# Performance work log

Hardware: AMD Instinct MI355X
Metric: run time of the kernel (lower is better)

Reference implementation:

```python
import jax, jax.numpy as jnp
from jax import lax
import numpy as np

D_MODEL = 1024
BATCH = 4
SEQ = 4096
DEPTH = 4

HEAD_DIM = 64
GLA_WIDTH = 3 * D_MODEL // 8
HGRN_WIDTH = 3 * D_MODEL // 8
MLSTM_WIDTH = D_MODEL - GLA_WIDTH - HGRN_WIDTH
GLA_HEADS = GLA_WIDTH // HEAD_DIM
GLA_DK = HEAD_DIM // 2
GLA_GATE_RANK = 16
GLA_GATE_TAU = 16.0
HGRN_HEADS = HGRN_WIDTH // HEAD_DIM
HGRN_DK = HEAD_DIM
MLSTM_HEADS = MLSTM_WIDTH // HEAD_DIM
MLSTM_CONV = 4
D_FF = 4 * D_MODEL
CHUNK = 64
EPS = 1e-6
IN_SPLITS = (GLA_HEADS * GLA_DK, GLA_HEADS * GLA_DK, GLA_WIDTH, GLA_GATE_RANK, GLA_WIDTH,
             HGRN_HEADS * HGRN_DK, HGRN_HEADS * HGRN_DK, HGRN_WIDTH, HGRN_WIDTH,
             2 * MLSTM_WIDTH, MLSTM_WIDTH, MLSTM_HEADS, MLSTM_HEADS, MLSTM_WIDTH)
D_IN = sum(IN_SPLITS)
IN_OFFSETS = tuple(int(o) for o in np.cumsum(IN_SPLITS)[:-1])


def _rms(x):
    xf = x.astype(jnp.float32)
    return xf * lax.rsqrt(jnp.mean(xf * xf, axis=-1, keepdims=True) + EPS)


def modulated_rmsnorm(x, gain, shift, scale):
    y = _rms(x) * gain.astype(jnp.float32)
    y = y * (1.0 + scale[:, None]) + shift[:, None]
    return y.astype(x.dtype)


def split_heads(t, n_heads):
    return t.reshape(t.shape[:-1] + (n_heads, -1))


def head_rmsnorm(o, gain):
    return o * lax.rsqrt(jnp.mean(o * o, axis=-1, keepdims=True) + EPS) * gain.astype(jnp.float32)


def head_layernorm(h, gain):
    mu = jnp.mean(h, axis=-1, keepdims=True)
    hc = h - mu
    var = jnp.mean(hc * hc, axis=-1, keepdims=True)
    return hc * lax.rsqrt(var + EPS) * gain.astype(jnp.float32).reshape(h.shape[-2:])


def to_chunks(t):
    b, s = t.shape[:2]
    return jnp.moveaxis(t.reshape((b, s // CHUNK, CHUNK) + t.shape[2:]), 1, 0)


def gated_linear_attention(q, k, v, log_g):
    B, S, H, K = q.shape
    V = v.shape[-1]
    causal = jnp.tril(jnp.ones((CHUNK, CHUNK), bool))[None, :, :, None, None]

    def step(state, inp):
        qc, kc, vc, gc = inp
        b = jnp.cumsum(gc, axis=1)
        decay = jnp.exp(jnp.where(causal, b[:, :, None] - b[:, None, :], -jnp.inf))
        scores = jnp.einsum('bihk,bjhk,bijhk->bhij', qc, kc, decay)
        o = (jnp.einsum('bhij,bjhv->bihv', scores, vc)
             + jnp.einsum('bihk,bhkv->bihv', qc * jnp.exp(b), state))
        b_last = b[:, -1]
        state = (jnp.exp(b_last)[..., None] * state
                 + jnp.einsum('bjhk,bjhv->bhkv', kc * jnp.exp(b_last[:, None] - b), vc))
        return state, o

    f32 = jnp.float32
    xs = (to_chunks(q.astype(f32)), to_chunks(k.astype(f32)),
          to_chunks(v.astype(f32)), to_chunks(log_g.astype(f32)))
    _, o = lax.scan(step, jnp.zeros((B, H, K, V), f32), xs)
    return jnp.moveaxis(o, 0, 1).reshape(B, S, H, V)


def mlstm_chunkwise(q, k, v, log_i, log_f):
    B, S, H, Dh = q.shape
    N = S // CHUNK

    def blk(t):
        return jnp.moveaxis(t.reshape((B, N, CHUNK) + t.shape[2:]), 3, 1)

    q, k, v, log_i, log_f = blk(q), blk(k), blk(v), blk(log_i), blk(log_f)
    b = jnp.cumsum(log_f, axis=-1)
    causal = jnp.tril(jnp.ones((CHUNK, CHUNK), bool))
    log_w = jnp.where(causal, b[..., :, None] - b[..., None, :] + log_i[..., None, :], -jnp.inf)
    m_intra = jnp.max(log_w, axis=-1)
    b_last = b[..., -1]
    w_state = b_last[..., None] - b + log_i
    m_local = jnp.max(w_state, axis=-1)
    p_state = jnp.exp(w_state - m_local[..., None])
    u = jnp.einsum('bhnc,bhncd,bhnce->bhnde', p_state, k, v)
    nu = jnp.einsum('bhnc,bhncd->bhnd', p_state, k)

    def step(carry, inp):
        c_st, n_st, m = carry
        a_n, ml_n, u_n, nu_n = inp
        m_new = jnp.maximum(a_n + m, ml_n)
        s_old = jnp.exp(a_n + m - m_new)
        s_loc = jnp.exp(ml_n - m_new)
        c_new = s_old[..., None, None] * c_st + s_loc[..., None, None] * u_n
        n_new = s_old[..., None] * n_st + s_loc[..., None] * nu_n
        return (c_new, n_new, m_new), (c_st, n_st, m)

    f32 = jnp.float32
    init = (jnp.zeros((B, H, Dh, Dh), f32), jnp.zeros((B, H, Dh), f32), jnp.zeros((B, H), f32))
    xs = (jnp.moveaxis(b_last, 2, 0), jnp.moveaxis(m_local, 2, 0),
          jnp.moveaxis(u, 2, 0), jnp.moveaxis(nu, 2, 0))
    _, (c_prev, n_prev, m_prev) = lax.scan(step, init, xs)
    c_prev = jnp.moveaxis(c_prev, 0, 2)
    n_prev = jnp.moveaxis(n_prev, 0, 2)
    m_prev = jnp.moveaxis(m_prev, 0, 2)
    m_inter = b + m_prev[..., None]
    m_t = jnp.maximum(m_inter, m_intra)
    p = jnp.exp(log_w - m_t[..., None]) * jnp.einsum('bhnid,bhnjd->bhnij', q, k)
    s_inter = jnp.exp(m_inter - m_t)
    num = (jnp.einsum('bhnij,bhnje->bhnie', p, v)
           + s_inter[..., None] * jnp.einsum('bhnid,bhnde->bhnie', q, c_prev))
    den = jnp.sum(p, axis=-1) + s_inter * jnp.einsum('bhnid,bhnd->bhni', q, n_prev)
    h = num / jnp.maximum(jnp.abs(den), jnp.exp(-m_t))[..., None]
    return h.transpose(0, 2, 3, 1, 4).reshape(B, S, H, Dh)


def causal_depthwise_conv(x, w):
    return lax.conv_general_dilated(
        x, w[:, None, :].astype(x.dtype), window_strides=(1,), padding=[(MLSTM_CONV - 1, 0)],
        dimension_numbers=('NWC', 'WIO', 'NWC'), feature_group_count=x.shape[-1])


def gla_group(q, k, v, g_low, g_out, w_gate, b_gate, norm_gain):
    f32 = jnp.float32
    B, S, _ = q.shape
    q = split_heads(q.astype(f32), GLA_HEADS) * GLA_DK ** -0.5
    k = split_heads(k.astype(f32), GLA_HEADS)
    v = split_heads(v, GLA_HEADS)
    gate_logits = (g_low @ w_gate).astype(f32) + b_gate.astype(f32)
    log_g = split_heads(jax.nn.log_sigmoid(gate_logits) / GLA_GATE_TAU, GLA_HEADS)
    o = gated_linear_attention(q, k, v, log_g)
    o = head_rmsnorm(o, norm_gain) * jax.nn.silu(split_heads(g_out.astype(f32), GLA_HEADS))
    return o.reshape(B, S, GLA_WIDTH)


def hgrn2_group(q, f, i, g_out, lower_bound, norm_gain):
    f32 = jnp.float32
    B, S, _ = q.shape
    lb = lower_bound.reshape(HGRN_HEADS, HGRN_DK)
    f = split_heads(f.astype(f32), HGRN_HEADS)
    log_f = jnp.logaddexp(jnp.log(lb), jnp.log1p(-lb) + jax.nn.log_sigmoid(f))
    k = (1.0 - lb) * jax.nn.sigmoid(-f)
    q = jax.nn.silu(split_heads(q.astype(f32), HGRN_HEADS))
    o = gated_linear_attention(q, k, split_heads(i, HGRN_HEADS), log_f)
    o = head_rmsnorm(o, norm_gain) * jax.nn.sigmoid(split_heads(g_out.astype(f32), HGRN_HEADS))
    return o.reshape(B, S, HGRN_WIDTH)


def mlstm_group(qk_pre, v, i_pre, f_pre, g_out, conv_w, gate_b, norm_gain):
    f32 = jnp.float32
    B, S, _ = v.shape
    qk = jax.nn.silu(causal_depthwise_conv(qk_pre, conv_w).astype(f32))
    q, k = jnp.split(qk, 2, axis=-1)
    q = split_heads(q, MLSTM_HEADS)
    k = split_heads(k, MLSTM_HEADS) * HEAD_DIM ** -0.5
    gate_b = gate_b.astype(f32)
    log_i = i_pre.astype(f32) + gate_b[:MLSTM_HEADS]
    log_f = jax.nn.log_sigmoid(f_pre.astype(f32) + gate_b[MLSTM_HEADS:])
    h = mlstm_chunkwise(q, k, split_heads(v.astype(f32), MLSTM_HEADS), log_i, log_f)
    h = head_layernorm(h, norm_gain) * jax.nn.sigmoid(split_heads(g_out.astype(f32), MLSTM_HEADS))
    return h.reshape(B, S, MLSTM_WIDTH)


def setup_inputs(seed: int = 0) -> dict:
    key = jax.random.key(seed)
    ks = jax.random.split(key, 22)
    f32 = jnp.float32

    def nrm(k, shape, std):
        return jax.random.normal(k, shape, f32) * std

    forget_bias = jnp.linspace(3.0, 6.0, MLSTM_HEADS, dtype=f32)[None, :] + nrm(ks[15], (DEPTH, MLSTM_HEADS), 0.1)
    return {
        'x': nrm(ks[0], (BATCH, SEQ, D_MODEL), 1.0),
        'c': nrm(ks[1], (BATCH, D_MODEL), 1.0),
        'w_ada': nrm(ks[2], (DEPTH, D_MODEL, 6 * D_MODEL), 0.5 * D_MODEL ** -0.5),
        'b_ada': nrm(ks[3], (DEPTH, 6 * D_MODEL), 0.02),
        'norm_mix': 1.0 + nrm(ks[4], (DEPTH, D_MODEL), 0.02),
        'norm_mlp': 1.0 + nrm(ks[5], (DEPTH, D_MODEL), 0.02),
        'w_in': nrm(ks[6], (DEPTH, D_MODEL, D_IN), D_MODEL ** -0.5),
        'gla_w_gate': nrm(ks[7], (DEPTH, GLA_GATE_RANK, GLA_HEADS * GLA_DK), GLA_GATE_RANK ** -0.5),
        'gla_b_gate': nrm(ks[8], (DEPTH, GLA_HEADS * GLA_DK), 0.1),
        'gla_norm': 1.0 + nrm(ks[9], (DEPTH, HEAD_DIM), 0.02),
        'hgrn_lb_logits': nrm(ks[10], (DEPTH, HGRN_HEADS * HGRN_DK), 0.1),
        'hgrn_norm': 1.0 + nrm(ks[11], (DEPTH, HEAD_DIM), 0.02),
        'mlstm_conv': nrm(ks[12], (DEPTH, MLSTM_CONV, 2 * MLSTM_WIDTH), MLSTM_CONV ** -0.5),
        'mlstm_gate_b': jnp.concatenate([nrm(ks[14], (DEPTH, MLSTM_HEADS), 0.1), forget_bias], axis=-1),
        'mlstm_norm': 1.0 + nrm(ks[16], (DEPTH, MLSTM_WIDTH), 0.02),
        'w_out': nrm(ks[17], (DEPTH, D_MODEL, D_MODEL), D_MODEL ** -0.5),
        'w_ff1': nrm(ks[18], (DEPTH, D_MODEL, D_FF), D_MODEL ** -0.5),
        'w_ff2': nrm(ks[19], (DEPTH, D_FF, D_MODEL), D_FF ** -0.5),
        'final_norm': 1.0 + nrm(ks[20], (D_MODEL,), 0.02),
    }


def reference(x, c, w_ada, b_ada, norm_mix, norm_mlp, w_in, gla_w_gate, gla_b_gate, gla_norm,
              hgrn_lb_logits, hgrn_norm, mlstm_conv, mlstm_gate_b, mlstm_norm, w_out, w_ff1, w_ff2,
              final_norm):
    f32 = jnp.float32
    cond = jax.nn.silu(c.astype(f32))
    lb_cum = jnp.cumsum(jax.nn.softmax(hgrn_lb_logits.astype(f32), axis=0), axis=0)
    lower_bounds = lb_cum - lb_cum[0]
    for l in range(DEPTH):
        mod = cond @ w_ada[l].astype(f32) + b_ada[l].astype(f32)
        shift1, scale1, gate1, shift2, scale2, gate2 = jnp.split(mod, 6, axis=-1)
        h = modulated_rmsnorm(x, norm_mix[l], shift1, scale1)
        z = h @ w_in[l]
        (gq, gk, gv, glow, gout, hq, hf, hi, hout,
         mqk, mv, mi, mf, mout) = jnp.split(z, IN_OFFSETS, axis=-1)
        mixed = jnp.concatenate([
            gla_group(gq, gk, gv, glow, gout, gla_w_gate[l], gla_b_gate[l], gla_norm[l]),
            hgrn2_group(hq, hf, hi, hout, lower_bounds[l], hgrn_norm[l]),
            mlstm_group(mqk, mv, mi, mf, mout, mlstm_conv[l], mlstm_gate_b[l], mlstm_norm[l]),
        ], axis=-1).astype(x.dtype)
        x = x + gate1[:, None].astype(x.dtype) * (mixed @ w_out[l])
        h = modulated_rmsnorm(x, norm_mlp[l], shift2, scale2)
        ff = jnp.square(jax.nn.relu(h @ w_ff1[l])) @ w_ff2[l]
        x = x + gate2[:, None].astype(x.dtype) * ff
    return (_rms(x) * final_norm.astype(f32)).astype(x.dtype)
```

## Files before the change

### kernel.hip

```cpp
#include <hip/hip_runtime.h>
#include <cstdint>
#include <cstdio>

namespace cfg {
constexpr int D = 1024, NB = 4, S = 4096, L = 4, M = NB * S, DIN = 3736, DFF = 4096, NIN = 4096  ;
constexpr int GQ = 0, GK = 192, GV = 384, GLOW = 768, GOUT = 784, HQ = 1168, HF = 1552, HI = 1936, HOUT = 2320,
              MQK = 2704, MV = 3216, MI = 3472, MF = 3476, MOUT = 3480;
constexpr float EPS = 1e-6f;
constexpr size_t MiB = 1u << 20;
constexpr size_t WS_CTL = 0, CTL_ZERO_BYTES = 1 * MiB;
constexpr size_t WS_MOD = 256 * 1024;
constexpr size_t WS_LB = 1 * MiB;
constexpr size_t WS_GMUL = 1 * MiB + 64 * 1024;
constexpr size_t WS_BIAS = 2 * MiB;
constexpr size_t WS_MG = 3 * MiB;
constexpr size_t WS_SSQ = 4 * MiB;
constexpr size_t WS_VEC = 5 * MiB;
constexpr size_t WS_W = 8 * MiB, W_LAYER = 26 * MiB;
constexpr size_t W_IN = 0, W_OUT = 8 * MiB, W_1 = 10 * MiB, W_2 = 18 * MiB;
constexpr size_t WS_XN = 112 * MiB;
constexpr size_t WS_MIX = 144 * MiB;
constexpr size_t WS_Z = 176 * MiB;
constexpr size_t WS_U = 304 * MiB;
constexpr size_t WS_END = 356 * MiB;
}
using namespace cfg;

#define GAS __attribute__((address_space(1)))
#define LAS __attribute__((address_space(3)))
typedef unsigned short bf16;
typedef unsigned v4u __attribute__((ext_vector_type(4)));
typedef unsigned v2u __attribute__((ext_vector_type(2)));
typedef float f32x4 __attribute__((ext_vector_type(4)));
typedef float f32x16 __attribute__((ext_vector_type(16)));
typedef short bf16x8 __attribute__((ext_vector_type(8)));
typedef GAS unsigned gu32;
#define RLX_AGENT __ATOMIC_RELAXED, __HIP_MEMORY_SCOPE_AGENT

__device__ __forceinline__ unsigned f2bf(float f) { unsigned u = __builtin_bit_cast(unsigned, f); return (u + 0x7fffu + ((u >> 16) & 1u)) >> 16; }
__device__ __forceinline__ unsigned pk2(float lo, float hi) { return f2bf(lo) | (f2bf(hi) << 16); }
__device__ __forceinline__ float bf2f(unsigned short h) { return __builtin_bit_cast(float, (unsigned)h << 16); }
__device__ __forceinline__ float sigmoidf_(float x) { return 1.f / (1.f + __expf(-x)); }
__device__ __forceinline__ float siluf_(float x) { return x * sigmoidf_(x); }
__device__ __forceinline__ float logsigmoidf_(float x) { return fminf(x, 0.f) - log1pf(__expf(-fabsf(x))); }
__device__ __forceinline__ float wave_sum(float v) {
#pragma unroll
    for (int o = 1; o < 64; o <<= 1) v += __shfl_xor(v, o);
    return v;
}
__host__ __device__ __forceinline__ int in_src(int np) {
    const int pn = np >> 8, tc = np & 255, bj = tc >> 7, wc = (tc >> 5) & 3, n = (tc >> 4) & 1, g = tc & 15;
    if (pn < 6) { const int gh = pn;
        if (wc < 2) { const int c = 16 * wc + g;
            if (bj == 0) return (n == 0 ? GQ : GK) + gh * 32 + c;
            if (n == 0) return -2 - (gh * 32 + c);
            if (gh == 0 && wc == 0 && g < 8) return (g < 4) ? MI + g : MF + (g - 4);
            return -1; }
        const int e = 32 * (wc - 2) + 16 * n + g; return (bj == 0 ? GV : GOUT) + gh * 64 + e; }
    if (pn < 12) { const int hh = pn - 6, c = 16 * wc + g; const int base = bj == 0 ? (n == 0 ? HQ : HF) : (n == 0 ? HI : HOUT); return base + hh * 64 + c; }
    const int mh = pn - 12, grp = tc >> 6, c = tc & 63;
    return (grp == 0 ? MQK : grp == 1 ? MQK + 256 : grp == 2 ? MV : MOUT) + mh * 64 + c;
}
namespace pg8 {
#define PG8_LAS __attribute__((address_space(3)))
typedef unsigned short bf16_t;
typedef short bf16x8 __attribute__((ext_vector_type(8)));
typedef float f32x4 __attribute__((ext_vector_type(4)));
typedef unsigned u32x4 __attribute__((ext_vector_type(4)));
constexpr int BM = 256, BK = 64, HALF = 128, HTB = HALF * BK * 2  , STAGE_BYTES = 8 * HTB, NXCD = 8, WGM = 8;

__host__ __device__ __forceinline__ int lds_byte(int r, int c) { const int st = (r >> 4) * 2 + (c >> 5), rr = r & 15, cc = c & 31, ob = rr * 64 + cc * 2; return st * 1024 + (ob ^ (((ob >> 9) & 1) << 5)); }
__host__ __device__ __forceinline__ void stage_rc(int b, int& R, int& C) { const int st = b / 1024, sb = b % 1024, swz = sb ^ (((sb >> 9) & 1) << 5); R = (st >> 1) * 16 + swz / 64; C = (st & 1) * 32 + (swz % 64) / 2; }
__host__ __device__ __forceinline__ int perm32(int rho) { const int n = rho >> 4, i = rho & 15; return 8 * (i >> 2) + 4 * n + (i & 3); }

struct Unit { int pm, pn; };
struct Gemm { const bf16_t* A; const bf16_t* Bt; int M, N, K; };

struct StaticOrder {
    int nM, nN, nwg, G, c;
    __host__ __device__ void init(int M, int N, int G_, int c_) { nM = M / BM; nN = N / BM; nwg = nM * nN; G = G_; c = c_; }
    __host__ __device__ bool next(int i, Unit& u) const {
        const long L = (long)i * G + c; if (L >= nwg) return false;
        int wgid = (int)L; { const int q = nwg / NXCD, r = nwg % NXCD, xcd = wgid % NXCD, off = wgid / NXCD; wgid = (xcd < r ? xcd * (q + 1) : r * (q + 1) + (xcd - r) * q) + off; }
        const int nig = WGM * nN, gid = wgid / nig, fm = gid * WGM, gsz = (nM - fm) < WGM ? (nM - fm) : WGM;
        u.pm = fm + ((wgid % nig) % gsz); u.pn = (wgid % nig) / gsz; return true;
    }
    __device__ __forceinline__ void a_ready(const Unit&) const {}
    __device__ __forceinline__ void done(const Unit&) const {}
};

typedef float f32x2 __attribute__((ext_vector_type(2)));
typedef unsigned u32x2 __attribute__((ext_vector_type(2)));
__device__ __forceinline__ unsigned cvt_pk_bf16(float lo, float hi) { typedef __bf16 bf16x2_t __attribute__((ext_vector_type(2))); f32x2 v = {lo, hi}; bf16x2_t b = __builtin_convertvector(v, bf16x2_t); return __builtin_bit_cast(unsigned, b); }
__device__ __forceinline__ float row_rstd(const float* ssq, int row, int fq) {
    const f32x4 p = *(const f32x4*)(ssq + (size_t)row * 16 + 4 * fq); float s = (p[0] + p[1]) + (p[2] + p[3]);
    s += __shfl_xor(s, 16); s += __shfl_xor(s, 32);
    return rsqrtf(s * (1.0f / 1024.0f) + 1e-6f);
}
struct EpiRes {
// ... 273 lines not shown
#define XCD_BAR_WORDS 3456
#define XB_SPIN_CAP (1u << 18)

__device__ __forceinline__ unsigned xb_ld(unsigned* p)              { return __hip_atomic_load(p, __ATOMIC_RELAXED, __HIP_MEMORY_SCOPE_AGENT); }
__device__ __forceinline__ unsigned xb_add(unsigned* p, unsigned v) { return __hip_atomic_fetch_add(p, v, __ATOMIC_RELAXED, __HIP_MEMORY_SCOPE_AGENT); }
__device__ __forceinline__ unsigned xb_xcc_id() { return (unsigned)__builtin_amdgcn_s_getreg((3 << 11) | 20) & 0xFu; }
#define XB_SPIN(cond, bar) do { unsigned _sp = 0; while (cond) { __builtin_amdgcn_s_sleep(1); \
    if ((++_sp & 255u) == 0u) { if (xb_ld(&(bar)[XB_TMO])) break; if (_sp > XB_SPIN_CAP) { atomicAdd(&(bar)[XB_TMO], 1u); break; } } } } while (0)

struct XcdBarrier {
    unsigned* bar; unsigned x;
    volatile LAS unsigned* st;
};

__device__ __forceinline__ XcdBarrier xcd_barrier_post(unsigned* bar, volatile LAS unsigned* st) {
    XcdBarrier b; b.bar = bar; b.x = xb_xcc_id(); b.st = st;
    if (threadIdx.x == 0) (void)xb_add(&bar[XB_XCNT(b.x)], 1u);
    return b;
}
__device__ __forceinline__ void xcd_barrier_complete(unsigned* bar, unsigned x, unsigned& nloc, unsigned& nx) {
    const unsigned G = gridDim.x * gridDim.y * gridDim.z;
    unsigned sum, cnt, mine, sp = 0u;
    for (;;) {
        sum = 0u; cnt = 0u; mine = 0u;
#pragma unroll
        for (unsigned j = 0; j < 16; ++j) { const unsigned c = xb_ld(&bar[XB_XCNT(j)]); sum += c; cnt += (c > 0u) ? 1u : 0u; mine = (j == x) ? c : mine; }
        if (sum == G) break;
        __builtin_amdgcn_s_sleep(1);
        if ((++sp & 255u) == 0u) { if (xb_ld(&bar[XB_TMO])) break; if (sp > XB_SPIN_CAP) { atomicAdd(&bar[XB_TMO], 1u); break; } }
    }
    nloc = mine > 0u ? mine : 1u; nx = cnt > 0u ? cnt : 1u;
}

__device__ __forceinline__ void xcd_barrier(const XcdBarrier& b) {
    asm volatile("s_waitcnt vmcnt(0)" ::: "memory");
    __syncthreads();
    if (threadIdx.x == 0) {
        unsigned* bar = b.bar;
        __builtin_amdgcn_s_waitcnt(0);
        unsigned nloc = b.st[0], nx = b.st[1];
        if (nloc == 0u) { xcd_barrier_complete(bar, b.x, nloc, nx); b.st[0] = nloc; b.st[1] = nx; }
        const unsigned old = xb_add(&bar[XB_XSUB(b.x)], 1u);
        const unsigned gen = old / nloc;
        if (old + 1u == (gen + 1u) * nloc) {
            __builtin_amdgcn_fence(__ATOMIC_RELEASE, "agent");
            asm volatile("s_waitcnt vmcnt(0)" ::: "memory");
            const unsigned og = xb_add(&bar[XB_TOP], 1u);
            const unsigned tg = og / nx;
            if (og + 1u == (tg + 1u) * nx) xb_add(&bar[XB_TOPGEN], 1u);
            else XB_SPIN(xb_ld(&bar[XB_TOPGEN]) == tg, bar);
            __builtin_amdgcn_fence(__ATOMIC_ACQUIRE, "agent");
            xb_add(&bar[XB_XGEN(b.x)], 1u);
            asm volatile("s_waitcnt vmcnt(0)" ::: "memory");
        } else {
            XB_SPIN(xb_ld(&bar[XB_XGEN(b.x)]) == gen, bar);
            __builtin_amdgcn_fence(__ATOMIC_ACQUIRE, "agent");
            asm volatile("s_waitcnt vmcnt(0)" ::: "memory");
        }
    }
    __syncthreads();
}
constexpr int NWAVES = 8;
constexpr int RING_BYTES = 131072, MISC_OFF = RING_BYTES + 320, LDS_BYTES = 147456;
#define LDS_WAIT() asm volatile("s_waitcnt lgkmcnt(0)" ::: "memory")
#define VM_WAIT() asm volatile("s_waitcnt vmcnt(0)" ::: "memory")

struct Args { const float* in[19]; float* out; unsigned char* ws; int ph_lo, ph_hi, li, pad; };
enum { I_X = 0, I_C, I_WADA, I_BADA, I_NMIX, I_NMLP, I_WIN, I_GWG, I_GBG, I_GNORM, I_LBL, I_HNORM, I_MCONV, I_MGB, I_MNORM, I_WOUT, I_WFF1, I_WFF2, I_FNORM };

__device__ __forceinline__ void phase_p0a(const Args& a, LAS unsigned char* lds, int tid) {
    LAS float* cond = (LAS float*)lds;
    const float* c = a.in[I_C];
    for (int i = tid; i < NB * D; i += NWAVES * 64) cond[i] = siluf_(c[i]);
    __syncthreads();
    float* modp = (float*)(a.ws + WS_U);
    const float* w_ada = a.in[I_WADA];
    const int G = gridDim.x;
    for (int t = blockIdx.x * (NWAVES * 64) + tid; t < L * 16 * 1536; t += G * NWAVES * 64) {
        const int n4 = t % 1536, kc = (t / 1536) % 16, l = t / (1536 * 16);
        const float* w = w_ada + ((size_t)l * D + kc * 64) * (6 * D) + n4 * 4;
        f32x4 acc[4];
#pragma unroll
        for (int b = 0; b < 4; ++b) acc[b] = (f32x4){0.f, 0.f, 0.f, 0.f};
#pragma unroll 8
        for (int k = 0; k < 64; ++k) { const f32x4 wv = *(const f32x4*)(w + (size_t)k * (6 * D));
#pragma unroll
            for (int b = 0; b < 4; ++b) acc[b] += cond[b * D + kc * 64 + k] * wv; }
#pragma unroll
        for (int b = 0; b < 4; ++b) *(f32x4*)(&modp[((size_t)kc * L * NB + l * NB + b) * 6 * D + n4 * 4]) = acc[b];
    }
    __syncthreads();
}
__device__ __forceinline__ void phase_p0b(const Args& a, int tid) {
    const float* modp = (const float*)(a.ws + WS_U); float* mod = (float*)(a.ws + WS_MOD); const float* b_ada = a.in[I_BADA];
    for (int i = blockIdx.x * (NWAVES * 64) + tid; i < L * NB * 1536; i += gridDim.x * NWAVES * 64) {
        const int n4 = i % 1536, lb_ = i / 1536, l = lb_ / NB;
        f32x4 s = *(const f32x4*)(b_ada + l * 6 * D + n4 * 4);
#pragma unroll
        for (int kc = 0; kc < 16; ++kc) s += *(const f32x4*)(&modp[((size_t)kc * L * NB + lb_) * 6 * D + n4 * 4]);
        *(f32x4*)(&mod[(size_t)lb_ * 6 * D + n4 * 4]) = s;
    }
    if (blockIdx.x == 0 && tid < 384) {
        const float* logits = a.in[I_LBL]; float* lb = (float*)(a.ws + WS_LB);
        float v0 = logits[tid], v1 = logits[384 + tid], v2 = logits[768 + tid], v3 = logits[1152 + tid];
        const float mx = fmaxf(fmaxf(v0, v1), fmaxf(v2, v3));
        v0 = __expf(v0 - mx); v1 = __expf(v1 - mx); v2 = __expf(v2 - mx); v3 = __expf(v3 - mx);
        const float inv = 1.f / (v0 + v1 + v2 + v3);
        lb[tid] = 0.f; lb[384 + tid] = v1 * inv; lb[768 + tid] = (v1 + v2) * inv; lb[1152 + tid] = (v1 + v2 + v3) * inv;
    }
}

__device__ __forceinline__ void conv_item(const Args& a, int it, LAS float* scr, int lane) {
    const int l = it / 416, r = it % 416;
    int kind, nb, kpart = 0;
    if (r < 128) { kind = 0; nb = r; } else if (r < 160) { kind = 1; nb = r - 128; } else if (r < 288) { kind = 2; nb = r - 160; } else { kind = 3; nb = (r - 288) >> 2; kpart = (r - 288) & 3; }
    const float* W; int N, K; bf16* WT; unsigned char* wl = a.ws + WS_W + (size_t)l * W_LAYER;
    if (kind == 0) { W = a.in[I_WIN] + (size_t)l * D * DIN; N = DIN; K = D; WT = (bf16*)(wl + W_IN); }
    else if (kind == 1) { W = a.in[I_WOUT] + (size_t)l * D * D; N = D; K = D; WT = (bf16*)(wl + W_OUT); }
    else if (kind == 2) { W = a.in[I_WFF1] + (size_t)l * D * DFF; N = DFF; K = D; WT = (bf16*)(wl + W_1); }
    else { W = a.in[I_WFF2] + (size_t)l * DFF * D; N = D; K = DFF; WT = (bf16*)(wl + W_2); }
    const int n0 = nb * 32, nl = lane & 31, kh = lane >> 5;
    int code = n0 + nl; if (kind == 0) code = in_src(n0 + nl);
    float wg[16];
#pragma unroll
    for (int q = 0; q < 16; ++q) wg[q] = 0.f;
    if (code <= -2) { const int ch = -(code + 2); const float* g = a.in[I_GWG] + (size_t)l * 16 * 192 + ch;
#pragma unroll
        for (int q = 0; q < 16; ++q) wg[q] = g[q * 192]; }
    const bool want_bias = (kind == 0 || kind == 2);
    const float* shiftp = (const float*)(a.ws + WS_MOD) + (size_t)l * NB * 6 * D + (kind == 0 ? 0 : 3) * D;
    float ab0 = 0.f, ab1 = 0.f, ab2 = 0.f, ab3 = 0.f;
    for (int kt = 0; kt < 16; ++kt) {
        const int k0 = kpart * 1024 + kt * 64;
#pragma unroll 4
        for (int i = 0; i < 32; ++i) { const int kk = 2 * i + kh; const float* wr_ = W + (size_t)(k0 + kk) * N;
            float v;
            if (code >= 0) v = wr_[code];
            else if (code == -1) v = 0.f;
            else { const f32x4 g0 = *(const f32x4*)(wr_ + GLOW), g1 = *(const f32x4*)(wr_ + GLOW + 4), g2 = *(const f32x4*)(wr_ + GLOW + 8), g3 = *(const f32x4*)(wr_ + GLOW + 12);
                v = g0[0] * wg[0] + g0[1] * wg[1] + g0[2] * wg[2] + g0[3] * wg[3] + g1[0] * wg[4] + g1[1] * wg[5] + g1[2] * wg[6] + g1[3] * wg[7]
                  + g2[0] * wg[8] + g2[1] * wg[9] + g2[2] * wg[10] + g2[3] * wg[11] + g3[0] * wg[12] + g3[1] * wg[13] + g3[2] * wg[14] + g3[3] * wg[15]; }
            scr[kk * 33 + nl] = v;
            if (want_bias) { const float* sp = shiftp + k0 + kk; ab0 += sp[0] * v; ab1 += sp[6 * D] * v; ab2 += sp[12 * D] * v; ab3 += sp[18 * D] * v; } }
        LDS_WAIT(); asm volatile("" ::: "memory");
        const int c = lane & 7;
#pragma unroll
        for (int j = 0; j < 4; ++j) { const int n = (lane >> 3) + 8 * j; const LAS float* s = scr + (8 * c) * 33 + n;
            v4u o; o.x = pk2(s[0 * 33], s[1 * 33]); o.y = pk2(s[2 * 33], s[3 * 33]); o.z = pk2(s[4 * 33], s[5 * 33]); o.w = pk2(s[6 * 33], s[7 * 33]);
            *(GAS v4u*)(WT + (size_t)(n0 + n) * K + k0 + 8 * c) = o; }
        LDS_WAIT(); asm volatile("" ::: "memory");
    }
    if (want_bias) {
        ab0 += __shfl_xor(ab0, 32); ab1 += __shfl_xor(ab1, 32); ab2 += __shfl_xor(ab2, 32); ab3 += __shfl_xor(ab3, 32);
        if (lane < 32) { float* bias = (float*)(a.ws + WS_BIAS) + (kind == 0 ? 0 : (size_t)L * NB * 4096) + (size_t)l * NB * 4096 + n0 + lane;
            bias[0] = ab0; bias[4096] = ab1; bias[8192] = ab2; bias[12288] = ab3; }
    }
}
__device__ __forceinline__ void phase_p1(const Args& a, LAS unsigned char* lds, int tid, int lane, int wave) {
    const int G = gridDim.x, gw = blockIdx.x * NWAVES + wave, NGW = G * NWAVES;
    const float* mod = (const float*)(a.ws + WS_MOD);
    { float* gm = (float*)(a.ws + WS_GMUL);
      for (int i = blockIdx.x * (NWAVES * 64) + tid; i < L * 2 * NB * D; i += G * NWAVES * 64) { const int k = i & 1023, b = (i >> 10) & 3, w = (i >> 12) & 1, l = i >> 13;
          const float gain = (w ? a.in[I_NMLP] : a.in[I_NMIX])[l * D + k]; gm[i] = gain * (1.f + mod[(size_t)(l * NB + b) * 6 * D + (w ? 4 : 1) * D + k]); } }
    { const float* x = a.in[I_X]; bf16* xn = (bf16*)(a.ws + WS_XN); float* ssq = (float*)(a.ws + WS_SSQ); const float* nm = a.in[I_NMIX];
      for (int row = gw; row < M; row += NGW) { const int b = row >> 12; const GAS f32x4* xr = (const GAS f32x4*)(x + (size_t)row * D) + lane; float s = 0.f;
          GAS unsigned long long* o8 = (GAS unsigned long long*)(xn + (size_t)row * D) + lane;
#pragma unroll
          for (int j = 0; j < 4; ++j) { const f32x4 v = xr[64 * j]; s += (v[0] * v[0] + v[1] * v[1]) + (v[2] * v[2] + v[3] * v[3]); const int k = 4 * lane + 256 * j;
              const f32x4 g = *(const f32x4*)(nm + k); const f32x4 sc = *(const f32x4*)(mod + (size_t)b * 6 * D + D + k); const f32x4 p = v * g * (sc + 1.f);
              o8[64 * j] = (unsigned long long)pk2(p[0], p[1]) | ((unsigned long long)pk2(p[2], p[3]) << 32); }
          s = wave_sum(s);
          if (lane < 16) ssq[(size_t)row * 16 + lane] = (lane == 0) ? s : 0.f; } }
    { LAS float* scr = (LAS float*)(lds + wave * 16384);
      for (int it = gw; it < L * 416; it += NGW) conv_item(a, it, scr, lane); }
}
__device__ __forceinline__ void phase_final(const Args& a, int lane, int wave) {
    const int gw = blockIdx.x * NWAVES + wave, NGW = gridDim.x * NWAVES; const float* fn = a.in[I_FNORM];
    for (int row = gw; row < M; row += NGW) { GAS f32x4* xr = (GAS f32x4*)(a.out + (size_t)row * D) + lane; f32x4 v[4]; float s = 0.f;
#pragma unroll
        for (int j = 0; j < 4; ++j) { v[j] = xr[64 * j]; s += (v[j][0] * v[j][0] + v[j][1] * v[j][1]) + (v[j][2] * v[j][2] + v[j][3] * v[j][3]); }
        const float rs = rsqrtf(wave_sum(s) * (1.f / D) + EPS);
#pragma unroll
        for (int j = 0; j < 4; ++j) { const f32x4 g = *(const f32x4*)(fn + 4 * lane + 256 * j); xr[64 * j] = v[j] * rs * g; } }
}
typedef short v4i16_t __attribute__((ext_vector_type(4)));
typedef short s16x4 __attribute__((ext_vector_type(4)));
#define MFMA32(a, b, c) __builtin_amdgcn_mfma_f32_32x32x16_bf16((a), (b), (c), 0, 0, 0)
__device__ __forceinline__ s16x4 tr16(LAS const unsigned char* p) { return __builtin_bit_cast(s16x4, __builtin_amdgcn_ds_read_tr16_b64_v4i16((LAS v4i16_t*)p)); }
__device__ __forceinline__ bf16x8 cat8(s16x4 a, s16x4 b) { return __builtin_shufflevector(a, b, 0, 1, 2, 3, 4, 5, 6, 7); }
__device__ __forceinline__ unsigned cvtpk(float lo, float hi) { typedef __bf16 bf16x2_t __attribute__((ext_vector_type(2))); typedef float f32x2_t __attribute__((ext_vector_type(2))); f32x2_t v = {lo, hi}; return __builtin_bit_cast(unsigned, __builtin_convertvector(v, bf16x2_t)); }
__device__ __forceinline__ bf16x8 pack8(const f32x16& x, int s) { v4u p; p.x = cvtpk(x[8 * s], x[8 * s + 1]); p.y = cvtpk(x[8 * s + 2], x[8 * s + 3]); p.z = cvtpk(x[8 * s + 4], x[8 * s + 5]); p.w = cvtpk(x[8 * s + 6], x[8 * s + 7]); return __builtin_bit_cast(bf16x8, p); }
__device__ __forceinline__ float fexp_(float x) { return __builtin_amdgcn_exp2f(x * 1.4426950408889634f); }
__device__ __forceinline__ float fsig_(float x) { return __builtin_amdgcn_rcpf(1.f + fexp_(-x)); }
constexpr size_t U_BN = 208 * 1024, SP_BN = 104 * 1024;
__device__ __forceinline__ int u_off(int head) { return head < 6 ? head * 8192 : head < 12 ? 49152 + (head - 6) * 16384 : 147456 + (head - 12) * 16384; }
template <int NB16> __device__ __forceinline__ void stage_img(LAS unsigned char* img, const bf16* src, int lane) {
    constexpr int RPI = 64 / NB16;
#pragma unroll
    for (int i = 0; i < 64 / RPI; ++i) { const int row = i * RPI + lane / NB16, ch = lane % NB16; const v4u v = *(const v4u*)(src + (size_t)row * 4096 + ch * 8); *(LAS v4u*)(img + row * (NB16 * 16) + ch * 16) = v; }
}
template <int KCH> __device__ __forceinline__ void ktv(f32x16 (&U)[KCH / 32][2], LAS const unsigned char* kimg, LAS const unsigned char* vimg, int lane) {
    const int h = lane >> 5, g16 = (lane >> 4) & 1, q = (lane & 15) >> 2, p = lane & 3;
#pragma unroll
    for (int cb = 0; cb < KCH / 32; ++cb)
#pragma unroll
        for (int vb = 0; vb < 2; ++vb)
#pragma unroll
            for (int r = 0; r < 16; ++r) U[cb][vb][r] = 0.f;
#pragma unroll
    for (int s = 0; s < 4; ++s) { const int t0 = 16 * s + 8 * h + q; bf16x8 A[KCH / 32], B[2];
#pragma unroll
        for (int cb = 0; cb < KCH / 32; ++cb) A[cb] = cat8(tr16(kimg + t0 * (KCH * 2) + (32 * cb + 16 * g16 + 4 * p) * 2), tr16(kimg + (t0 + 4) * (KCH * 2) + (32 * cb + 16 * g16 + 4 * p) * 2));
#pragma unroll
        for (int vb = 0; vb < 2; ++vb) B[vb] = cat8(tr16(vimg + t0 * 128 + (32 * vb + 16 * g16 + 4 * p) * 2), tr16(vimg + (t0 + 4) * 128 + (32 * vb + 16 * g16 + 4 * p) * 2));
#pragma unroll
        for (int cb = 0; cb < KCH / 32; ++cb)
#pragma unroll
            for (int vb = 0; vb < 2; ++vb) U[cb][vb] = MFMA32(A[cb], B[vb], U[cb][vb]); }
}
template <int KCH> __device__ __forceinline__ void store_ut(const f32x16 (&U)[KCH / 32][2], float* UT, const float* el, int lane) {
    const int h = lane >> 5, r32 = lane & 31;
#pragma unroll
    for (int cb = 0; cb < KCH / 32; ++cb)
#pragma unroll
        for (int vb = 0; vb < 2; ++vb)
#pragma unroll
            for (int g = 0; g < 4; ++g) { const int c0 = 32 * cb + 8 * g + 4 * h; f32x4 o = {U[cb][vb][4 * g], U[cb][vb][4 * g + 1], U[cb][vb][4 * g + 2], U[cb][vb][4 * g + 3]};
                if (el) o = o * *(const f32x4*)(el + c0);
                *(f32x4*)(UT + (size_t)(32 * vb + r32) * KCH + c0) = o; }
}
template <int KCH> __device__ __forceinline__ void mix_c1_gh(const Args& a, LAS unsigned char* wl, int lane, int b, int n, int head) {
    asm volatile("" : "+v"(lane));
    const size_t row0 = (size_t)b * S + n * 64; const bf16* Zt = (const bf16*)(a.ws + WS_Z) + row0 * 4096 + head * 256;
    LAS unsigned char* kimg = wl; LAS unsigned char* vimg = wl + 8192;
    stage_img<KCH / 8>(kimg, Zt + KCH, lane); stage_img<8>(vimg, Zt + 128, lane);
    LDS_WAIT(); asm volatile("" ::: "memory");
    f32x16 U[KCH / 32][2]; ktv<KCH>(U, kimg, vimg, lane);
    const float* vp = (const float*)(a.ws + WS_VEC) + ((size_t)(b * 64 + n) * 16 + head) * 192;
// ... 167 lines not shown
    for (int vb = 0; vb < 2; ++vb)
#pragma unroll
        for (int s = 0; s < 4; ++s) { const bf16x8 A = *(const bf16x8*)(CpT + (size_t)(32 * vb + r32) * 64 + 16 * s + 8 * h); O[vb][0] = MFMA32(A, Qf[0][s], O[vb][0]); O[vb][1] = MFMA32(A, Qf[1][s], O[vb][1]); }
    { float qn0 = 0.f, qn1 = 0.f;
#pragma unroll
      for (int s = 0; s < 4; ++s) { const f32x4 n0 = *(const f32x4*)(vp + 128 + 16 * s + 8 * h), n1 = *(const f32x4*)(vp + 128 + 16 * s + 8 * h + 4);
#pragma unroll
          for (int j = 0; j < 4; ++j) { qn0 += bf2f((unsigned short)Qf[0][s][j]) * n0[j] + bf2f((unsigned short)Qf[0][s][4 + j]) * n1[j]; qn1 += bf2f((unsigned short)Qf[1][s][j]) * n0[j] + bf2f((unsigned short)Qf[1][s][4 + j]) * n1[j]; } }
      qn0 += __shfl_xor(qn0, 32); qn1 += __shfl_xor(qn1, 32); den[0] += si[0] * qn0; den[1] += si[1] * qn1; }
#pragma unroll
    for (int vb = 0; vb < 2; ++vb)
#pragma unroll
        for (int ib = 0; ib < 2; ++ib)
#pragma unroll
            for (int r = 0; r < 16; ++r) O[vb][ib][r] *= si[ib];
    LDS_WAIT(); asm volatile("" ::: "memory");
#pragma unroll
    for (int vb = 0; vb < 2; ++vb)
#pragma unroll
        for (int jb = 0; jb < 2; ++jb)
#pragma unroll
            for (int s2 = 0; s2 < 2; ++s2) { const int t0 = 32 * jb + 16 * s2 + 4 * h + q; LAS const unsigned char* cp = vimg + (32 * vb + 16 * g16 + 4 * p) * 2;
                const bf16x8 A = cat8(tr16(cp + t0 * 128), tr16(cp + (t0 + 8) * 128));
                if (jb == 0) { O[vb][0] = MFMA32(A, P00[s2], O[vb][0]); O[vb][1] = MFMA32(A, P01[s2], O[vb][1]); } else O[vb][1] = MFMA32(A, P11[s2], O[vb][1]); }
    const float* gain = a.in[I_MNORM] + l * 256 + mh * 64; bf16* mixed = (bf16*)(a.ws + WS_MIX);
#pragma unroll
    for (int ib = 0; ib < 2; ++ib) { const float inv = 1.f / fmaxf(fabsf(den[ib]), fexp_(-(bi[ib] + Mc[ib]))); float sm = 0.f;
#pragma unroll
        for (int vb = 0; vb < 2; ++vb)
#pragma unroll
            for (int r = 0; r < 16; ++r) { O[vb][ib][r] *= inv; sm += O[vb][ib][r]; }
        sm += __shfl_xor(sm, 32); const float mu = sm * (1.f / 64.f); float sv = 0.f;
#pragma unroll
        for (int vb = 0; vb < 2; ++vb)
#pragma unroll
            for (int r = 0; r < 16; ++r) { const float dlt = O[vb][ib][r] - mu; sv += dlt * dlt; }
        sv += __shfl_xor(sv, 32); const float rn = rsqrtf(sv * (1.f / 64.f) + EPS); const size_t row = row0 + 32 * ib + r32;
#pragma unroll
        for (int vb = 0; vb < 2; ++vb)
#pragma unroll
            for (int g = 0; g < 4; ++g) { const int vc0 = 32 * vb + 8 * g + 4 * h; const f32x4 gn = *(const f32x4*)(gain + vc0); const v2u gw = *(const v2u*)(Zt + (size_t)(32 * ib + r32) * 4096 + 192 + vc0);
                const float o0 = (O[vb][ib][4 * g] - mu) * rn * gn[0] * bf2f((unsigned short)(gw.x & 0xffffu)), o1 = (O[vb][ib][4 * g + 1] - mu) * rn * gn[1] * bf2f((unsigned short)(gw.x >> 16));
                const float o2 = (O[vb][ib][4 * g + 2] - mu) * rn * gn[2] * bf2f((unsigned short)(gw.y & 0xffffu)), o3 = (O[vb][ib][4 * g + 3] - mu) * rn * gn[3] * bf2f((unsigned short)(gw.y >> 16));
                v2u w; w.x = cvtpk(o0, o1); w.y = cvtpk(o2, o3); *(v2u*)(mixed + row * D + (12 + mh) * 64 + vc0) = w; } }
    LDS_WAIT(); asm volatile("" ::: "memory");
}
__device__ __forceinline__ void phase_c1(const Args& a, LAS unsigned char* lds, int lane, int wave, int l) {
    LAS unsigned char* wl = lds + wave * 16384; const int gw = blockIdx.x * NWAVES + wave, NGW = gridDim.x * NWAVES;
    for (int id = gw, k = 0; id < NB * 64 * 16; id += NGW, ++k) { const int bn = id >> 4, head = (id + 8 * k) & 15, b = bn >> 6, n = bn & 63;
        if (head < 6) mix_c1_gh<32>(a, wl, lane, b, n, head); else if (head < 12) mix_c1_gh<64>(a, wl, lane, b, n, head); else mix_c1_m(a, wl, lane, b, n, head - 12, l); }
}
__device__ __forceinline__ void phase_c3(const Args& a, LAS unsigned char* lds, int lane, int wave, int l) {
    LAS unsigned char* wl = lds + wave * 16384; const int gw = blockIdx.x * NWAVES + wave, NGW = gridDim.x * NWAVES;
    for (int id = gw, k = 0; id < NB * 64 * 16; id += NGW, ++k) { const int bn = id >> 4, head = (id + 8 * k) & 15, b = bn >> 6, n = bn & 63;
        if (head < 6) mix_c3_gh<32>(a, wl, lane, b, n, head, l); else if (head < 12) mix_c3_gh<64>(a, wl, lane, b, n, head, l); else mix_c3_m(a, wl, lane, b, n, head - 12, l); }
}
__device__ __forceinline__ void phase_c2(const Args& a, int tid) {
    constexpr int TPB = 6 * 512 + 6 * 1024 + 4 * 1040;
    const unsigned char* ws = a.ws; float* vecb = (float*)(a.ws + WS_VEC);
    for (int task = blockIdx.x * (NWAVES * 64) + tid; task < NB * TPB; task += gridDim.x * NWAVES * 64) {
        const int b = task / TPB; int r = task % TPB; int head, qi;
        if (r < 3072) { head = r >> 9; qi = r & 511; } else if (r < 9216) { head = 6 + ((r - 3072) >> 10); qi = (r - 3072) & 1023; } else { head = 12 + (r - 9216) / 1040; qi = (r - 9216) % 1040; }
        const int uo = u_off(head);
        if (head < 12) { const int KCH = head < 6 ? 32 : 64; const int c0 = (qi * 4) % KCH; f32x4 st = (f32x4){0.f, 0.f, 0.f, 0.f};
#pragma unroll 4
            for (int n = 0; n < 64; ++n) { const size_t bn = (size_t)(b * 64 + n); const float* vp = vecb + (bn * 16 + head) * 192;
                const f32x4 er = *(const f32x4*)(vp + c0), ed = *(const f32x4*)(vp + 128 + c0); const f32x4 u = *(const f32x4*)(ws + WS_U + bn * U_BN + uo + (size_t)qi * 16);
                const f32x4 sp = st * er; v2u w; w.x = cvtpk(sp[0], sp[1]); w.y = cvtpk(sp[2], sp[3]); *(v2u*)(a.ws + WS_XN + bn * SP_BN + uo / 2 + (size_t)qi * 8) = w;
                st = ed * st + u; }
        } else { f32x4 st = (f32x4){0.f, 0.f, 0.f, 0.f}; float m = 0.f; const bool isvec = qi >= 1024; const int dq = qi - 1024;
#pragma unroll 4
            for (int n = 0; n < 64; ++n) { const size_t bn = (size_t)(b * 64 + n); float* vp = vecb + (bn * 16 + head) * 192;
                const float amax = vp[0], blast = vp[1]; const float mnew = fmaxf(blast + m, blast + amax), so = fexp_(blast + m - mnew), sl = fexp_(blast + amax - mnew);
                if (!isvec) { const f32x4 u = *(const f32x4*)(ws + WS_U + bn * U_BN + uo + (size_t)qi * 16);
                    v2u w; w.x = cvtpk(st[0], st[1]); w.y = cvtpk(st[2], st[3]); *(v2u*)(a.ws + WS_XN + bn * SP_BN + uo / 2 + (size_t)qi * 8) = w; st = st * so + u * sl; }
                else { const f32x4 nu = *(const f32x4*)(vp + 64 + 4 * dq); *(f32x4*)(vp + 128 + 4 * dq) = st; if (dq == 0) vp[2] = m; st = st * so + nu * sl; }
                m = mnew; }
        }
    }
}
constexpr int NPL = 7;
constexpr int NPRE = 3;
constexpr int NPH = NPRE + NPL * L + 1;
#ifndef MK_ONE_LAUNCH
#define MK_ONE_LAUNCH 1
#endif
__global__ void __launch_bounds__(NWAVES * 64, 2) mk_fwd(Args args) {
    extern __shared__ __attribute__((aligned(16))) unsigned char lds_raw[];
    LAS unsigned char* lds = (LAS unsigned char*)lds_raw;
    volatile LAS unsigned* MISC = (volatile LAS unsigned*)(lds + MISC_OFF);
    const int tid0 = threadIdx.x;
    for (int u = tid0; u < (LDS_BYTES - RING_BYTES) / 4; u += NWAVES * 64) ((LAS unsigned*)(lds + RING_BYTES))[u] = 0u;
    __syncthreads();
    unsigned* ctl = (unsigned*)(args.ws + WS_CTL);
    XcdBarrier bar; bar.bar = ctl + 4096; bar.x = 0; bar.st = nullptr;
    if (args.ph_hi - args.ph_lo > 1) bar = xcd_barrier_post(ctl + 4096, MISC + 8);
    unsigned char* ws = args.ws;
    for (int p = args.ph_lo; p < args.ph_hi; ++p) {
        int tid = tid0; asm volatile("" : "+v"(tid));
        const int lane = tid & 63, wave = __builtin_amdgcn_readfirstlane(tid >> 6);
        if (p == 0) phase_p0a(args, lds, tid);
        else if (p == 1) phase_p0b(args, tid);
        else if (p == 2) phase_p1(args, lds, tid, lane, wave);
        else if (p == NPH - 1) phase_final(args, lane, wave);
        else {
            const int l = (p - NPRE) / NPL, j = (p - NPRE) % NPL;
            unsigned char* wl = ws + WS_W + (size_t)l * W_LAYER;
            const float* mod_l = (const float*)(ws + WS_MOD) + (size_t)l * NB * 6 * D;
            float* ssq = (float*)(ws + WS_SSQ);
            if (j == 0) {
                pg8::Gemm g{(const bf16*)(ws + WS_XN), (const bf16*)(wl + W_IN), M, NIN, D}; pg8::StaticOrder S; S.init(M, NIN, gridDim.x, (int)blockIdx.x);
                pg8::EpiIn E{(bf16*)(ws + WS_Z), (float*)(ws + WS_VEC), (float*)(ws + WS_MG), (const float*)(ws + WS_BIAS) + (size_t)l * NB * 4096, ssq, (const float*)(ws + WS_LB) + l * 384, args.in[I_GBG] + l * 192};
                pg8::gemm_phase<pg8::EpiIn, pg8::StaticOrder, true, true>(lds, g, S, E);
            } else if (j == 1) { phase_c1(args, lds, lane, wave, l);
            } else if (j == 2) { phase_c2(args, tid);
            } else if (j == 3) { phase_c3(args, lds, lane, wave, l);
            } else if (j == 4) {
                pg8::Gemm g{(const bf16*)(ws + WS_MIX), (const bf16*)(wl + W_OUT), M, D, D}; pg8::StaticOrder S; S.init(M, D, gridDim.x, (int)blockIdx.x);
                pg8::EpiRes E{l == 0 ? args.in[I_X] : args.out, args.out, mod_l + 2 * D, (const float*)(ws + WS_GMUL) + (size_t)(l * 2 + 1) * NB * D, (bf16*)(ws + WS_XN), ssq};
                pg8::gemm_phase<pg8::EpiRes, pg8::StaticOrder, true, true>(lds, g, S, E);
            } else if (j == 5) {
                pg8::Gemm g{(const bf16*)(ws + WS_XN), (const bf16*)(wl + W_1), M, DFF, D}; pg8::StaticOrder S; S.init(M, DFF, gridDim.x, (int)blockIdx.x);
                pg8::EpiFF1 E{(bf16*)(ws + WS_Z), (const float*)(ws + WS_BIAS) + (size_t)(L + l) * NB * 4096, ssq};
                pg8::gemm_phase<pg8::EpiFF1, pg8::StaticOrder, true, true>(lds, g, S, E);
            } else {
                pg8::Gemm g{(const bf16*)(ws + WS_Z), (const bf16*)(wl + W_2), M, D, DFF}; pg8::StaticOrder S; S.init(M, D, gridDim.x, (int)blockIdx.x);
                pg8::EpiRes E{args.out, args.out, mod_l + 5 * D, l + 1 < L ? (const float*)(ws + WS_GMUL) + (size_t)((l + 1) * 2) * NB * D : nullptr, (bf16*)(ws + WS_XN), ssq};
                pg8::gemm_phase<pg8::EpiRes, pg8::StaticOrder, true, true>(lds, g, S, E);
            }
        }
        if (p + 1 < args.ph_hi) xcd_barrier(bar);
    }
}

extern "C" void kernel_launch(void* const* d_in, const int* in_sizes, int n_in, void* d_out, int out_size, void* d_ws, size_t ws_size, hipStream_t stream) {
    static int grid = 0;
    if (grid == 0) {
        if (n_in != 19 || out_size != M * D || ws_size < WS_END) { fprintf(stderr, "kernel_launch: unexpected shapes (n_in %d out %d ws %zu)\n", n_in, out_size, ws_size); grid = -1; return; }
        int dev = 0, cus = 0, per_cu = 0;
        if (hipGetDevice(&dev) != hipSuccess || hipDeviceGetAttribute(&cus, hipDeviceAttributeMultiprocessorCount, dev) != hipSuccess) { grid = -1; return; }
        if (hipFuncSetAttribute((const void*)mk_fwd, hipFuncAttributeMaxDynamicSharedMemorySize, LDS_BYTES) != hipSuccess) { fprintf(stderr, "kernel_launch: hipFuncSetAttribute failed\n"); grid = -1; return; }
        if (hipOccupancyMaxActiveBlocksPerMultiprocessor(&per_cu, (const void*)mk_fwd, NWAVES * 64, LDS_BYTES) != hipSuccess || per_cu < 1) { fprintf(stderr, "kernel_launch: occupancy query says %d blocks/CU\n", per_cu); grid = -1; (void)hipGetLastError(); return; }
        grid = cus;
    }
    if (grid < 0) return;
    (void)hipMemsetAsync((char*)d_ws + WS_CTL, 0, CTL_ZERO_BYTES, stream);
    Args a{};
    for (int i = 0; i < 19; ++i) a.in[i] = (const float*)d_in[i];
    a.out = (float*)d_out; a.ws = (unsigned char*)d_ws;
#if MK_ONE_LAUNCH
    a.ph_lo = 0; a.ph_hi = NPH; a.li = 0;
    hipLaunchKernelGGL(mk_fwd, dim3(grid), dim3(NWAVES * 64), LDS_BYTES, stream, a);
#else
    for (int p = 0; p < NPH; ++p) { a.ph_lo = p; a.ph_hi = p + 1; a.li = 0; hipLaunchKernelGGL(mk_fwd, dim3(grid), dim3(NWAVES * 64), LDS_BYTES, stream, a); }
#endif
}
```

Before: 3.122 ms.

## Prefold GLA gate weights and software-pipeline weight conversion with vectorized bias

Precomputes the GLA low-rank gate projection folded into W_in once in phase p0b, so the weight conversion no longer computes a 16-term dot product per element. The conversion loop now prefetches the next 64-row tile into registers and computes the adaLN shift bias from vectorized shift loads after the LDS transpose. It also adds compile-time phase-repeat instrumentation that is off by default, and raises an unroll factor. The extra register arrays and the new fold pass add register pressure and work to the setup phase.

```diff
diff --git a/kernel.hip b/kernel.hip
--- a/kernel.hip
+++ b/kernel.hip
@@ -15,6 +15,7 @@
 constexpr size_t WS_BIAS = 2 * MiB;
 constexpr size_t WS_MG = 3 * MiB;
 constexpr size_t WS_SSQ = 4 * MiB;
+constexpr size_t WS_FOLD = 304 * MiB + 8 * MiB;
 constexpr size_t WS_VEC = 5 * MiB;
 constexpr size_t WS_W = 8 * MiB, W_LAYER = 26 * MiB;
 constexpr size_t W_IN = 0, W_OUT = 8 * MiB, W_1 = 10 * MiB, W_2 = 18 * MiB;
@@ -454,7 +455,7 @@
         f32x4 acc[4];
 #pragma unroll
         for (int b = 0; b < 4; ++b) acc[b] = (f32x4){0.f, 0.f, 0.f, 0.f};
-#pragma unroll 8
+#pragma unroll 16
         for (int k = 0; k < 64; ++k) { const f32x4 wv = *(const f32x4*)(w + (size_t)k * (6 * D));
 #pragma unroll
             for (int b = 0; b < 4; ++b) acc[b] += cond[b * D + kc * 64 + k] * wv; }
@@ -472,6 +473,12 @@
         for (int kc = 0; kc < 16; ++kc) s += *(const f32x4*)(&modp[((size_t)kc * L * NB + lb_) * 6 * D + n4 * 4]);
         *(f32x4*)(&mod[(size_t)lb_ * 6 * D + n4 * 4]) = s;
     }
+    { float* wgf = (float*)(a.ws + WS_FOLD); const float* w_in = a.in[I_WIN]; const float* w_gate = a.in[I_GWG];
+      for (int i = blockIdx.x * (NWAVES * 64) + tid; i < L * D * 192; i += gridDim.x * NWAVES * 64) { const int ch = i % 192, k = (i / 192) % D, l = i / (192 * D);
+          const float* wr_ = w_in + ((size_t)l * D + k) * DIN + GLOW; const float* g = w_gate + (size_t)l * 16 * 192 + ch; float v = 0.f;
+#pragma unroll
+          for (int q = 0; q < 16; ++q) v += wr_[q] * g[q * 192];
+          wgf[i] = v; } }
     if (blockIdx.x == 0 && tid < 384) {
         const float* logits = a.in[I_LBL]; float* lb = (float*)(a.ws + WS_LB);
         float v0 = logits[tid], v1 = logits[384 + tid], v2 = logits[768 + tid], v3 = logits[1152 + tid];
@@ -483,6 +490,7 @@
 }
 
 __device__ __forceinline__ void conv_item(const Args& a, int it, LAS float* scr, int lane) {
+    asm volatile("" : "+v"(lane));
     const int l = it / 416, r = it % 416;
     int kind, nb, kpart = 0;
     if (r < 128) { kind = 0; nb = r; } else if (r < 160) { kind = 1; nb = r - 128; } else if (r < 288) { kind = 2; nb = r - 160; } else { kind = 3; nb = (r - 288) >> 2; kpart = (r - 288) & 3; }
@@ -492,40 +500,53 @@
     else if (kind == 2) { W = a.in[I_WFF1] + (size_t)l * D * DFF; N = DFF; K = D; WT = (bf16*)(wl + W_1); }
     else { W = a.in[I_WFF2] + (size_t)l * DFF * D; N = D; K = DFF; WT = (bf16*)(wl + W_2); }
     const int n0 = nb * 32, nl = lane & 31, kh = lane >> 5;
-    int code = n0 + nl; if (kind == 0) code = in_src(n0 + nl);
-    float wg[16];
-#pragma unroll
-    for (int q = 0; q < 16; ++q) wg[q] = 0.f;
-    if (code <= -2) { const int ch = -(code + 2); const float* g = a.in[I_GWG] + (size_t)l * 16 * 192 + ch;
-#pragma unroll
-        for (int q = 0; q < 16; ++q) wg[q] = g[q * 192]; }
+    const float* sp_ = W + n0 + nl; int pitch = N; float mul = 1.f;
+    if (kind == 0) { const int code = in_src(n0 + nl);
+        if (code >= 0) sp_ = W + code; else if (code == -1) { sp_ = W; mul = 0.f; } else { sp_ = (const float*)(a.ws + WS_FOLD) + (size_t)l * D * 192 + (-(code + 2)); pitch = 192; } }
+    sp_ += (size_t)(kpart * 1024 + kh) * pitch;
     const bool want_bias = (kind == 0 || kind == 2);
-    const float* shiftp = (const float*)(a.ws + WS_MOD) + (size_t)l * NB * 6 * D + (kind == 0 ? 0 : 3) * D;
-    float ab0 = 0.f, ab1 = 0.f, ab2 = 0.f, ab3 = 0.f;
+    const float* shiftp = (const float*)(a.ws + WS_MOD) + (size_t)l * NB * 6 * D + (kind == 0 ? 0 : 3) * D + kpart * 1024 + 8 * (lane & 7);
+    float ab[4][4];
+#pragma unroll
+    for (int j = 0; j < 4; ++j)
+#pragma unroll
+        for (int b = 0; b < 4; ++b) ab[j][b] = 0.f;
+    float cur[32], nxt[32];
+#pragma unroll
+    for (int i = 0; i < 32; ++i) cur[i] = sp_[(size_t)(2 * i) * pitch];
     for (int kt = 0; kt < 16; ++kt) {
         const int k0 = kpart * 1024 + kt * 64;
-#pragma unroll 4
-        for (int i = 0; i < 32; ++i) { const int kk = 2 * i + kh; const float* wr_ = W + (size_t)(k0 + kk) * N;
-            float v;
-            if (code >= 0) v = wr_[code];
-            else if (code == -1) v = 0.f;
-            else { const f32x4 g0 = *(const f32x4*)(wr_ + GLOW), g1 = *(const f32x4*)(wr_ + GLOW + 4), g2 = *(const f32x4*)(wr_ + GLOW + 8), g3 = *(const f32x4*)(wr_ + GLOW + 12);
-                v = g0[0] * wg[0] + g0[1] * wg[1] + g0[2] * wg[2] + g0[3] * wg[3] + g1[0] * wg[4] + g1[1] * wg[5] + g1[2] * wg[6] + g1[3] * wg[7]
-                  + g2[0] * wg[8] + g2[1] * wg[9] + g2[2] * wg[10] + g2[3] * wg[11] + g3[0] * wg[12] + g3[1] * wg[13] + g3[2] * wg[14] + g3[3] * wg[15]; }
-            scr[kk * 33 + nl] = v;
-            if (want_bias) { const float* sp = shiftp + k0 + kk; ab0 += sp[0] * v; ab1 += sp[6 * D] * v; ab2 += sp[12 * D] * v; ab3 += sp[18 * D] * v; } }
+        if (kt + 1 < 16) {
+#pragma unroll
+            for (int i = 0; i < 32; ++i) nxt[i] = sp_[(size_t)(64 * (kt + 1) + 2 * i) * pitch]; }
+#pragma unroll
+        for (int i = 0; i < 32; ++i) scr[(2 * i + kh) * 33 + nl] = cur[i] * mul;
         LDS_WAIT(); asm volatile("" ::: "memory");
         const int c = lane & 7;
+        f32x4 sh[4][2];
+        if (want_bias) {
+#pragma unroll
+            for (int b = 0; b < 4; ++b) { sh[b][0] = *(const f32x4*)(shiftp + b * 6 * D + 64 * kt); sh[b][1] = *(const f32x4*)(shiftp + b * 6 * D + 64 * kt + 4); } }
 #pragma unroll
         for (int j = 0; j < 4; ++j) { const int n = (lane >> 3) + 8 * j; const LAS float* s = scr + (8 * c) * 33 + n;
-            v4u o; o.x = pk2(s[0 * 33], s[1 * 33]); o.y = pk2(s[2 * 33], s[3 * 33]); o.z = pk2(s[4 * 33], s[5 * 33]); o.w = pk2(s[6 * 33], s[7 * 33]);
-            *(GAS v4u*)(WT + (size_t)(n0 + n) * K + k0 + 8 * c) = o; }
+            float e[8];
+#pragma unroll
+            for (int q = 0; q < 8; ++q) e[q] = s[q * 33];
+            v4u o; o.x = pk2(e[0], e[1]); o.y = pk2(e[2], e[3]); o.z = pk2(e[4], e[5]); o.w = pk2(e[6], e[7]);
+            *(GAS v4u*)(WT + (size_t)(n0 + n) * K + k0 + 8 * c) = o;
+            if (want_bias) {
+#pragma unroll
+                for (int b = 0; b < 4; ++b) ab[j][b] += (e[0] * sh[b][0][0] + e[1] * sh[b][0][1]) + (e[2] * sh[b][0][2] + e[3] * sh[b][0][3]) + (e[4] * sh[b][1][0] + e[5] * sh[b][1][1]) + (e[6] * sh[b][1][2] + e[7] * sh[b][1][3]); } }
         LDS_WAIT(); asm volatile("" ::: "memory");
+#pragma unroll
+        for (int i = 0; i < 32; ++i) cur[i] = nxt[i];
     }
     if (want_bias) {
-        ab0 += __shfl_xor(ab0, 32); ab1 += __shfl_xor(ab1, 32); ab2 += __shfl_xor(ab2, 32); ab3 += __shfl_xor(ab3, 32);
-        if (lane < 32) { float* bias = (float*)(a.ws + WS_BIAS) + (kind == 0 ? 0 : (size_t)L * NB * 4096) + (size_t)l * NB * 4096 + n0 + lane;
-            bias[0] = ab0; bias[4096] = ab1; bias[8192] = ab2; bias[12288] = ab3; }
+        float* bias = (float*)(a.ws + WS_BIAS) + (kind == 0 ? 0 : (size_t)L * NB * 4096) + (size_t)l * NB * 4096 + n0;
+#pragma unroll
+        for (int j = 0; j < 4; ++j)
+#pragma unroll
+            for (int b = 0; b < 4; ++b) { float v = ab[j][b]; v += __shfl_xor(v, 1); v += __shfl_xor(v, 2); v += __shfl_xor(v, 4); if ((lane & 7) == 0) bias[b * 4096 + (lane >> 3) + 8 * j] = v; }
     }
 }
 __device__ __forceinline__ void phase_p1(const Args& a, LAS unsigned char* lds, int tid, int lane, int wave) {
@@ -859,6 +880,12 @@
 constexpr int NPL = 7;
 constexpr int NPRE = 3;
 constexpr int NPH = NPRE + NPL * L + 1;
+#ifndef MK_REP_MASK
+#define MK_REP_MASK 0
+#endif
+#ifndef MK_REP_N
+#define MK_REP_N 1
+#endif
 #ifndef MK_ONE_LAUNCH
 #define MK_ONE_LAUNCH 1
 #endif
@@ -874,17 +901,22 @@
     if (args.ph_hi - args.ph_lo > 1) bar = xcd_barrier_post(ctl + 4096, MISC + 8);
     unsigned char* ws = args.ws;
     for (int p = args.ph_lo; p < args.ph_hi; ++p) {
+        const int kind = p < NPRE ? p : (p == NPH - 1 ? 10 : 3 + (p - NPRE) % NPL);
+        const int reps = ((MK_REP_MASK >> kind) & 1) ? 1 + MK_REP_N : 1;
+      for (int rr = 0; rr < reps; ++rr) {
+        const bool dry = rr > 0;
         int tid = tid0; asm volatile("" : "+v"(tid));
         const int lane = tid & 63, wave = __builtin_amdgcn_readfirstlane(tid >> 6);
         if (p == 0) phase_p0a(args, lds, tid);
         else if (p == 1) phase_p0b(args, tid);
         else if (p == 2) phase_p1(args, lds, tid, lane, wave);
-        else if (p == NPH - 1) phase_final(args, lane, wave);
+        else if (p == NPH - 1) { if (!dry) phase_final(args, lane, wave); }
         else {
             const int l = (p - NPRE) / NPL, j = (p - NPRE) % NPL;
             unsigned char* wl = ws + WS_W + (size_t)l * W_LAYER;
             const float* mod_l = (const float*)(ws + WS_MOD) + (size_t)l * NB * 6 * D;
             float* ssq = (float*)(ws + WS_SSQ);
+            float* xdst = dry ? (float*)(ws + WS_U) : args.out; bf16* xndst = dry ? (bf16*)(ws + WS_MIX) : (bf16*)(ws + WS_XN); float* ssqdst = dry ? (float*)(ws + WS_U + 64 * MiB) : ssq;
             if (j == 0) {
                 pg8::Gemm g{(const bf16*)(ws + WS_XN), (const bf16*)(wl + W_IN), M, NIN, D}; pg8::StaticOrder S; S.init(M, NIN, gridDim.x, (int)blockIdx.x);
                 pg8::EpiIn E{(bf16*)(ws + WS_Z), (float*)(ws + WS_VEC), (float*)(ws + WS_MG), (const float*)(ws + WS_BIAS) + (size_t)l * NB * 4096, ssq, (const float*)(ws + WS_LB) + l * 384, args.in[I_GBG] + l * 192};
@@ -894,7 +926,7 @@
             } else if (j == 3) { phase_c3(args, lds, lane, wave, l);
             } else if (j == 4) {
                 pg8::Gemm g{(const bf16*)(ws + WS_MIX), (const bf16*)(wl + W_OUT), M, D, D}; pg8::StaticOrder S; S.init(M, D, gridDim.x, (int)blockIdx.x);
-                pg8::EpiRes E{l == 0 ? args.in[I_X] : args.out, args.out, mod_l + 2 * D, (const float*)(ws + WS_GMUL) + (size_t)(l * 2 + 1) * NB * D, (bf16*)(ws + WS_XN), ssq};
+                pg8::EpiRes E{l == 0 ? args.in[I_X] : args.out, dry ? (float*)(ws + WS_Z) : args.out, mod_l + 2 * D, (const float*)(ws + WS_GMUL) + (size_t)(l * 2 + 1) * NB * D, dry ? (bf16*)(ws + WS_Z + 64 * MiB) : (bf16*)(ws + WS_XN), dry ? (float*)(ws + WS_Z + 96 * MiB) : ssq};
                 pg8::gemm_phase<pg8::EpiRes, pg8::StaticOrder, true, true>(lds, g, S, E);
             } else if (j == 5) {
                 pg8::Gemm g{(const bf16*)(ws + WS_XN), (const bf16*)(wl + W_1), M, DFF, D}; pg8::StaticOrder S; S.init(M, DFF, gridDim.x, (int)blockIdx.x);
@@ -902,11 +934,12 @@
                 pg8::gemm_phase<pg8::EpiFF1, pg8::StaticOrder, true, true>(lds, g, S, E);
             } else {
                 pg8::Gemm g{(const bf16*)(ws + WS_Z), (const bf16*)(wl + W_2), M, D, DFF}; pg8::StaticOrder S; S.init(M, D, gridDim.x, (int)blockIdx.x);
-                pg8::EpiRes E{args.out, args.out, mod_l + 5 * D, l + 1 < L ? (const float*)(ws + WS_GMUL) + (size_t)((l + 1) * 2) * NB * D : nullptr, (bf16*)(ws + WS_XN), ssq};
+                pg8::EpiRes E{args.out, xdst, mod_l + 5 * D, l + 1 < L ? (const float*)(ws + WS_GMUL) + (size_t)((l + 1) * 2) * NB * D : nullptr, xndst, ssqdst};
                 pg8::gemm_phase<pg8::EpiRes, pg8::StaticOrder, true, true>(lds, g, S, E);
             }
         }
-        if (p + 1 < args.ph_hi) xcd_barrier(bar);
+        if (p + 1 < args.ph_hi || rr + 1 < reps) xcd_barrier(bar);
+      }
     }
 }
 
```

Measured after the change: 2.767 ms. -11.4%, faster.
